# Kernel tuning notes

Hardware: AMD Instinct MI355X
Metric: run time of the kernel (lower is better)

Reference implementation:

```python
"""Hybrid interleaved decoder trunk: DEPTH pre-RMSNorm residual layers whose token mixer
cycles (layer i uses mixer i mod 3) retention -> chunked causal gMLP -> forgetting attention,
each followed by a dense SwiGLU FFN. All mixers are causal.

Inputs: x (BATCH, SEQ, D_MODEL) float32, positions (BATCH, SEQ) int32, and per-mixer
parameter stacks whose leading axis counts the layers that use that mixer.
Output: (BATCH, SEQ, D_MODEL).
"""
import jax
import jax.numpy as jnp
from jax import lax

D_MODEL = 2048
BATCH = 2
SEQ = 4096
DEPTH = 4

N_MIXERS = 3
CHUNK = 128
EPS = 1e-6

RET_HEADS = 8
RET_DK = D_MODEL // RET_HEADS
RET_DV = 2 * D_MODEL // RET_HEADS
RET_IN = 2 * RET_HEADS * RET_DK + 2 * RET_HEADS * RET_DV
ROPE_BASE = 10000.0

GMLP_DFFN = 6 * D_MODEL
GMLP_HALF = GMLP_DFFN // 2
GMLP_GROUPS = 8
GMLP_GW = GMLP_HALF // GMLP_GROUPS

FOX_HEADS = 16
FOX_HD = D_MODEL // FOX_HEADS
FOX_IN = 4 * FOX_HEADS * FOX_HD + FOX_HEADS

FFN_HIDDEN = -(-8 * D_MODEL // (3 * 256)) * 256

N_RET = (DEPTH + N_MIXERS - 1) // N_MIXERS
N_GMLP = (DEPTH + N_MIXERS - 2) // N_MIXERS
N_FOX = DEPTH // N_MIXERS


def rms_norm(x, g):
    xf = x.astype(jnp.float32)
    y = xf * lax.rsqrt(jnp.mean(xf * xf, axis=-1, keepdims=True) + EPS)
    return (y * g.astype(jnp.float32)).astype(x.dtype)


def standardize(x):
    xf = x.astype(jnp.float32)
    xc = xf - jnp.mean(xf, axis=-1, keepdims=True)
    return xc * lax.rsqrt(jnp.mean(xc * xc, axis=-1, keepdims=True) + EPS)


def rotary(t, positions):
    half = t.shape[-1] // 2
    inv_freq = ROPE_BASE ** (-jnp.arange(half, dtype=jnp.float32) / half)
    ang = positions.astype(jnp.float32)[:, :, None, None] * inv_freq
    cos, sin = jnp.cos(ang), jnp.sin(ang)
    t1, t2 = t[..., :half], t[..., half:]
    return jnp.concatenate([t1 * cos - t2 * sin, t2 * cos + t1 * sin], axis=-1)


def retention_mixer(h, positions, w_in, gn_g, w_out):
    """Multi-scale retention, chunkwise-recurrent form."""
    f32 = jnp.float32
    B, S, _ = h.shape
    H, dk, dv, C = RET_HEADS, RET_DK, RET_DV, CHUNK
    nc = S // C
    proj = h @ w_in
    q, k, v, g = jnp.split(proj, [H * dk, 2 * H * dk, 2 * H * dk + H * dv], axis=-1)
    q = rotary(q.astype(f32).reshape(B, S, H, dk), positions)
    k = rotary(k.astype(f32).reshape(B, S, H, dk), positions) * (dk ** -0.5)
    v = v.astype(f32).reshape(B, S, H, dv)

    def to_chunks(t):
        return t.reshape(B, nc, C, H, t.shape[-1]).transpose(1, 0, 3, 2, 4)

    log_gamma = jnp.log1p(-jnp.exp2(-5.0 - jnp.arange(H, dtype=f32)))
    idx = jnp.arange(C, dtype=f32)
    dist = idx[:, None] - idx[None, :]
    decay_in = jnp.where(dist >= 0,
                         jnp.exp(jnp.maximum(dist, 0.0)[None] * log_gamma[:, None, None]),
                         0.0)
    q_decay = jnp.exp((idx + 1.0)[None, :] * log_gamma[:, None])[..., None]
    k_decay = jnp.exp((C - 1.0 - idx)[None, :] * log_gamma[:, None])[..., None]
    chunk_decay = jnp.exp(C * log_gamma)[:, None, None]

    def step(state, xs):
        qi, ki, vi = xs
        scores = jnp.einsum('bhnd,bhmd->bhnm', qi, ki) * decay_in
        inner = jnp.einsum('bhnm,bhme->bhne', scores, vi)
        cross = jnp.einsum('bhnd,bhde->bhne', qi, state) * q_decay
        state = state * chunk_decay + jnp.einsum('bhmd,bhme->bhde', ki * k_decay, vi)
        return state, inner + cross

    state0 = jnp.zeros((B, H, dk, dv), f32)
    _, o = lax.scan(step, state0, (to_chunks(q), to_chunks(k), to_chunks(v)))
    o = o.transpose(1, 0, 3, 2, 4).reshape(B, S, H, dv)
    o = standardize(o).reshape(B, S, H * dv) * gn_g.astype(f32)
    y = jax.nn.silu(g.astype(f32)) * o
    return y.astype(h.dtype) @ w_out


def gmlp_mixer(h, w_in, ln_g, ln_b, w_s, b_s, w_out):
    """Spatial gating u * (W_s v + b) with causal 128x128 W_s per channel group, per chunk."""
    f32 = jnp.float32
    B, S, _ = h.shape
    G, gw, C = GMLP_GROUPS, GMLP_GW, CHUNK
    nc = S // C
    z = jax.nn.gelu(h @ w_in, approximate=False)
    u, v = jnp.split(z, 2, axis=-1)
    v = (standardize(v) * ln_g.astype(f32) + ln_b.astype(f32)).astype(h.dtype)
    v = v.reshape(B, nc, C, G, gw)
    w_causal = jnp.tril(w_s)
    mixed = jnp.einsum('gts,bnsgc->bntgc', w_causal, v) + b_s.T[None, None, :, :, None]
    y = u * mixed.reshape(B, S, GMLP_HALF)
    return y @ w_out


def fox_mixer(h, w_in, b_f, qn_g, kn_g, w_out):
    """Forgetting attention: softmax(q.k/sqrt(d) + c_t - c_s), c = cumsum log sigmoid forget gate."""
    f32 = jnp.float32
    B, S, _ = h.shape
    H, hd, C = FOX_HEADS, FOX_HD, CHUNK
    D = H * hd
    nb = S // C
    proj = h @ w_in
    q, k, v, g, f_logit = jnp.split(proj, [D, 2 * D, 3 * D, 4 * D], axis=-1)
    q = rms_norm(q.reshape(B, S, H, hd), qn_g).astype(f32)
    k = rms_norm(k.reshape(B, S, H, hd), kn_g).astype(f32)
    v = v.reshape(B, S, H, hd).astype(f32)
    log_f = jax.nn.log_sigmoid(f_logit.astype(f32) + b_f.astype(f32))
    c = jnp.cumsum(log_f, axis=1)
    scale = hd ** -0.5
    q_blocks = q.reshape(B, nb, C, H, hd).transpose(1, 0, 3, 2, 4)
    c_blocks = c.reshape(B, nb, C, H).transpose(1, 0, 3, 2)
    k_all = k.transpose(0, 2, 1, 3)
    v_all = v.transpose(0, 2, 1, 3)
    c_keys = c.transpose(0, 2, 1)
    key_pos = jnp.arange(S)

    def attend_block(args):
        qi, ci, bi = args
        q_pos = bi * C + jnp.arange(C)
        logits = (jnp.einsum('bhqd,bhkd->bhqk', qi, k_all) * scale
                  + (ci[..., :, None] - c_keys[:, :, None, :]))
        logits = jnp.where(key_pos[None, :] <= q_pos[:, None], logits, -jnp.inf)
        p = jax.nn.softmax(logits, axis=-1)
        return jnp.einsum('bhqk,bhkd->bhqd', p, v_all)

    o = lax.map(attend_block, (q_blocks, c_blocks, jnp.arange(nb)))
    o = o.transpose(1, 0, 3, 2, 4).reshape(B, S, D)
    y = jax.nn.sigmoid(g.astype(f32)) * o
    return y.astype(h.dtype) @ w_out


def swiglu(h, w_gate, w_up, w_down):
    return (jax.nn.silu(h @ w_gate) * (h @ w_up)) @ w_down


def _normal(key, shape, scale):
    return jax.random.normal(key, shape, jnp.float32) * scale


def setup_inputs(seed: int = 0) -> dict:
    key = jax.random.key(seed)
    ks = jax.random.split(key, 24)
    D = D_MODEL
    out_scale = (2.0 * DEPTH) ** -0.5
    return {
        "x": _normal(ks[0], (BATCH, SEQ, D), 1.0),
        "positions": jnp.broadcast_to(jnp.arange(SEQ, dtype=jnp.int32), (BATCH, SEQ)),
        "mix_norm_g": 1.0 + _normal(ks[1], (DEPTH, D), 0.1),
        "ffn_norm_g": 1.0 + _normal(ks[2], (DEPTH, D), 0.1),
        "ret_w_in": _normal(ks[3], (N_RET, D, RET_IN), D ** -0.5),
        "ret_gn_g": 1.0 + _normal(ks[4], (N_RET, RET_HEADS * RET_DV), 0.1),
        "ret_w_out": _normal(ks[5], (N_RET, RET_HEADS * RET_DV, D), (RET_HEADS * RET_DV) ** -0.5 * out_scale),
        "gmlp_w_in": _normal(ks[6], (N_GMLP, D, GMLP_DFFN), D ** -0.5),
        "gmlp_ln_g": 1.0 + _normal(ks[7], (N_GMLP, GMLP_HALF), 0.1),
        "gmlp_ln_b": _normal(ks[8], (N_GMLP, GMLP_HALF), 0.1),
        "gmlp_w_s": _normal(ks[9], (N_GMLP, GMLP_GROUPS, CHUNK, CHUNK), 0.5 * CHUNK ** -0.5),
        "gmlp_b_s": 1.0 + _normal(ks[10], (N_GMLP, GMLP_GROUPS, CHUNK), 0.1),
        "gmlp_w_out": _normal(ks[11], (N_GMLP, GMLP_HALF, D), GMLP_HALF ** -0.5 * out_scale),
        "fox_w_in": _normal(ks[12], (N_FOX, D, FOX_IN), D ** -0.5),
        "fox_b_f": jax.random.uniform(ks[13], (N_FOX, FOX_HEADS), jnp.float32, 1.0, 5.0),
        "fox_qn_g": 1.0 + _normal(ks[14], (N_FOX, FOX_HD), 0.1),
        "fox_kn_g": 1.0 + _normal(ks[15], (N_FOX, FOX_HD), 0.1),
        "fox_w_out": _normal(ks[16], (N_FOX, D, D), D ** -0.5 * out_scale),
        "ffn_w_gate": _normal(ks[17], (DEPTH, D, FFN_HIDDEN), D ** -0.5),
        "ffn_w_up": _normal(ks[18], (DEPTH, D, FFN_HIDDEN), D ** -0.5),
        "ffn_w_down": _normal(ks[19], (DEPTH, FFN_HIDDEN, D), FFN_HIDDEN ** -0.5 * out_scale),
    }


def reference(x, positions, mix_norm_g, ffn_norm_g,
              ret_w_in, ret_gn_g, ret_w_out,
              gmlp_w_in, gmlp_ln_g, gmlp_ln_b, gmlp_w_s, gmlp_b_s, gmlp_w_out,
              fox_w_in, fox_b_f, fox_qn_g, fox_kn_g, fox_w_out,
              ffn_w_gate, ffn_w_up, ffn_w_down):
    for i in range(DEPTH):
        kind, j = i % N_MIXERS, i // N_MIXERS
        h = rms_norm(x, mix_norm_g[i])
        if kind == 0:
            y = retention_mixer(h, positions, ret_w_in[j], ret_gn_g[j], ret_w_out[j])
        elif kind == 1:
            y = gmlp_mixer(h, gmlp_w_in[j], gmlp_ln_g[j], gmlp_ln_b[j],
                           gmlp_w_s[j], gmlp_b_s[j], gmlp_w_out[j])
        else:
            y = fox_mixer(h, fox_w_in[j], fox_b_f[j], fox_qn_g[j], fox_kn_g[j], fox_w_out[j])
        x = x + y
        h = rms_norm(x, ffn_norm_g[i])
        x = x + swiglu(h, ffn_w_gate[i], ffn_w_up[i], ffn_w_down[i])
    return x
```

## Files before the change

kernel.hip:

```cpp
#include <hip/hip_runtime.h>
#include <cstdio>
#include <cstdint>
#include <cmath>
namespace pg8 {
#define PG8_LAS __attribute__((address_space(3)))
typedef unsigned short bf16_t;
typedef short bf16x8 __attribute__((ext_vector_type(8)));
typedef float f32x4 __attribute__((ext_vector_type(4)));
typedef unsigned u32x4 __attribute__((ext_vector_type(4)));
constexpr int BM = 256, BK = 64, HALF = 128, HTB = HALF * BK * 2  , STAGE_BYTES = 8 * HTB, NXCD = 8, WGM = 8;

__host__ __device__ __forceinline__ int lds_byte(int r, int c) { const int st = (r >> 4) * 2 + (c >> 5), rr = r & 15, cc = c & 31, ob = rr * 64 + cc * 2; return st * 1024 + (ob ^ (((ob >> 9) & 1) << 5)); }
__host__ __device__ __forceinline__ void stage_rc(int b, int& R, int& C) { const int st = b / 1024, sb = b % 1024, swz = sb ^ (((sb >> 9) & 1) << 5); R = (st >> 1) * 16 + swz / 64; C = (st & 1) * 32 + (swz % 64) / 2; }
__host__ __device__ __forceinline__ int perm32(int rho) { const int n = rho >> 4, i = rho & 15; return 8 * (i >> 2) + 4 * n + (i & 3); }

struct Unit { int pm, pn; };
struct Gemm { const bf16_t* A; const bf16_t* Bt; int M, N, K; };

struct StaticOrder {
    int nM, nN, nwg, G, c;
    __host__ __device__ void init(int M, int N, int G_, int c_) { nM = M / BM; nN = N / BM; nwg = nM * nN; G = G_; c = c_; }
    __host__ __device__ bool next(int i, Unit& u) const {
        const long L = (long)i * G + c; if (L >= nwg) return false;
        int wgid = (int)L; { const int q = nwg / NXCD, r = nwg % NXCD, xcd = wgid % NXCD, off = wgid / NXCD; wgid = (xcd < r ? xcd * (q + 1) : r * (q + 1) + (xcd - r) * q) + off; }
// ... 251 lines not shown
            PG8_LDB(B0, 1, 0); PG8_SCHED; PG8_LDA(At, 1, 0); PG8_STAGE(PG8_SA(0, 1), a2 + hstep, voffA);
            PG8_WAIT_L(8); PG8_BAR; PG8_WAIT_L(0); PG8_MMA(0, 0, At, B0); PG8_BAR; PG8_SCHED;
            PG8_LDB(B1, 1, 1); PG8_STAGE(PG8_SB(1, 0), b3, voffB);
            PG8_BAR; PG8_WAIT_L(0); PG8_MMA(0, 1, At, B1); PG8_BAR;
            PG8_LDA(At, 1, 1); PG8_STAGE(PG8_SA(1, 0), a3, voffA);
            PG8_BAR; PG8_WAIT_L(0); PG8_MMA(1, 0, At, B0); PG8_BAR; PG8_SCHED;
            PG8_STAGE(PG8_SB(1, 1), b3 + hstep, voffB);
            PG8_WAIT_V(6); PG8_BAR; PG8_MMA(1, 1, At, B1); PG8_BAR;
            }
        }
        if constexpr (ALIGN_EPI) { if (wr == 0) PG8_BAR; }
        if constexpr (!Epi::AFTER_DRAIN) { E(acc, cur, wr, wc, fr, fq); S.done(cur); }
        if (!has_next) break;
#pragma unroll
        for (int a = 0; a < 2; ++a)
#pragma unroll
            for (int b = 0; b < 2; ++b)
#pragma unroll
                for (int m = 0; m < 4; ++m)
#pragma unroll
                    for (int n = 0; n < 2; ++n) acc[a][b][m][n] = (f32x4){0.f, 0.f, 0.f, 0.f};
        cur = nxt; cA = nA; cB = nB; ++ui;
        if constexpr (ALIGN_EPI) { if (wr == 1) PG8_BAR; }
    }
    PG8_WAIT_V(0);
    if constexpr (!ALIGN_EPI) { if (wr == 0) PG8_BAR; }
    PG8_BAR;
    if constexpr (Epi::AFTER_DRAIN) { E.fused(acc, cur, wr, wc, fr, fq, lds, wid, lane); S.done(cur); }
#undef PG8_SA
#undef PG8_SB
#undef PG8_STAGE
#undef PG8_LDA
#undef PG8_LDB
#undef PG8_MMA
#undef PG8_WAIT_V
#undef PG8_WAIT_L
#undef PG8_BAR
#undef PG8_SCHED
}
}

#ifndef PG8_SP2
#define PG8_SP2 true
#endif
#ifndef PG8_ALIGN
#define PG8_ALIGN true
#endif
constexpr int NWAVES = 8, NTHR = 512;
#ifndef MK_N_LAUNCHES
#define MK_N_LAUNCHES 1
#endif
constexpr int N_PHASES = 25;
constexpr int N_LAUNCHES = MK_N_LAUNCHES;
static_assert(N_LAUNCHES == 1 || N_LAUNCHES == N_PHASES, "MK_N_LAUNCHES is 1 or 25");

constexpr int BATCH = 2, SEQ = 4096, DM = 2048, M = BATCH * SEQ, DEPTH = 4;
constexpr int RET_N = 12288, GM_N = 12288, GM_HALF = 6144, FOX_LD = 8208, FOX_N = 8192, FFN_H = 5632, FFN_N2 = 2 * FFN_H;
constexpr float EPS = 1e-6f;
constexpr float LOG2E = 1.4426950408889634f;

constexpr size_t MiB = (size_t)1 << 20;
constexpr size_t WS_CTL = 0, CTL_ZERO_BYTES = 1 * MiB;
constexpr size_t WS_W_RET_IN = 1 * MiB, SZ_W_RET_IN = 48 * MiB;
constexpr size_t WS_W_RET_OUT = 97 * MiB, SZ_W_RET_OUT = 16 * MiB;
constexpr size_t WS_W_GM_IN = 129 * MiB, WS_W_GM_OUT = 177 * MiB, WS_W_FOX_IN = 201 * MiB, WS_W_FOX_OUT = 233 * MiB;
constexpr size_t WS_W_GU = 241 * MiB, SZ_W_GU = 44 * MiB;
constexpr size_t WS_W_DN = 417 * MiB, SZ_W_DN = 22 * MiB;
constexpr size_t WS_ROPE_C = 505 * MiB, WS_ROPE_S = 509 * MiB;
constexpr size_t WS_H = 513 * MiB;
constexpr size_t WS_A = 545 * MiB;
constexpr size_t WS_B = 737 * MiB;
constexpr size_t WS_C = 833 * MiB;
constexpr size_t WS_MISC = 897 * MiB, WS_RSP = 913 * MiB, WS_END = 921 * MiB;
constexpr size_t MISC_PART = 0, MISC_RSTAT = 8 * MiB, MISC_LF = 9 * MiB;
constexpr int CW_BAR = 4096;

constexpr int RING_OFF = 0, RING_BYTES = 131072;
constexpr int LDSCTL_OFF = RING_BYTES, MISC_OFF = LDSCTL_OFF + 320;
constexpr int RSTAB_OFF = LDSCTL_OFF + 1024;
constexpr int LDS_BYTES = 147456;
static_assert(MISC_OFF + 128 <= LDS_BYTES, "LDS map");

#define GAS __attribute__((address_space(1)))
#define LAS __attribute__((address_space(3)))
typedef unsigned short bf16;
typedef unsigned v4u __attribute__((ext_vector_type(4)));
typedef unsigned v2u __attribute__((ext_vector_type(2)));
typedef float f32x4 __attribute__((ext_vector_type(4)));
typedef float f32x2 __attribute__((ext_vector_type(2)));
typedef short bf16x8 __attribute__((ext_vector_type(8)));
typedef short s16x4 __attribute__((ext_vector_type(4)));
typedef GAS unsigned gu32;
typedef LAS unsigned char* ldsp;
#define RLX_AGENT __ATOMIC_RELAXED, __HIP_MEMORY_SCOPE_AGENT
#define LDS_WAIT() asm volatile("s_waitcnt lgkmcnt(0)" ::: "memory")
using pg8::cvtpk;
__device__ __forceinline__ float bflo(unsigned w) { return __uint_as_float(w << 16); }
__device__ __forceinline__ float bfhi(unsigned w) { return __uint_as_float(w & 0xffff0000u); }
#define MFMA16(a, b, c) __builtin_amdgcn_mfma_f32_16x16x32_bf16((a), (b), (c), 0, 0, 0)
__device__ __forceinline__ bf16x8 frag_row(const ldsp tile, int RS, int lane) { return *(const LAS bf16x8*)(tile + (lane & 15) * RS + (lane >> 4) * 16); }
typedef short v4i16_t __attribute__((ext_vector_type(4)));
__device__ __forceinline__ s16x4 vtr(const ldsp p) { return __builtin_bit_cast(s16x4, __builtin_amdgcn_ds_read_tr16_b64_v4i16((LAS v4i16_t*)p)); }
__device__ __forceinline__ bf16x8 frag_tr(const ldsp tile, int RS, int lane) {
    const ldsp a = tile + (8 * (lane >> 4) + ((lane & 15) >> 2)) * RS + 8 * (lane & 3);
    const s16x4 lo = vtr(a), hi = vtr(a + 4 * RS);
    return (bf16x8){lo[0], lo[1], lo[2], lo[3], hi[0], hi[1], hi[2], hi[3]};
}
// ... 78 lines not shown
    for (int o = 1; o < 64; o <<= 1) v += __shfl_xor(v, o);
    return v;
}
__device__ __forceinline__ float log_sigmoid(float z) { return fminf(z, 0.f) - log1pf(expf(-fabsf(z))); }

__device__ __forceinline__ void transpose_job(Frame& F, const float* W, int K, int ld, int ncols, bf16* WT, int ilv, const float* gvec) {
    LAS float* scr = (LAS float*)(F.lds + RING_OFF + F.wave * 16384);
    const int gw = F.vcu * NWAVES + F.wave, NGW = F.G * NWAVES, lane = F.lane;
    const int nblk = ncols / 32, nitems = (K / 64) * nblk;
    for (int it = gw; it < nitems; it += NGW) {
        const int kb = it / nblk, nb = it % nblk, k0 = 64 * kb, n0 = 32 * nb;
        const int drow0 = ilv == 0 ? n0 : ((n0 >> 7) * 256 + (n0 & 127) + (ilv == 2 ? 128 : 0));
#pragma unroll 8
        for (int i = 0; i < 32; ++i) { const int kk = 2 * i + (lane >> 5); scr[kk * 33 + (lane & 31)] = W[(size_t)(k0 + kk) * ld + n0 + (lane & 31)]; }
        LDS_WAIT(); asm volatile("" ::: "memory");
        const int c = lane & 7;
        f32x4 ga = {1.f, 1.f, 1.f, 1.f}, gb = {1.f, 1.f, 1.f, 1.f};
        if (gvec) { ga = *(const f32x4*)(gvec + k0 + 8 * c); gb = *(const f32x4*)(gvec + k0 + 8 * c + 4); }
#pragma unroll
        for (int j = 0; j < 4; ++j) { const int n = (lane >> 3) + 8 * j; const LAS float* s = scr + (8 * c) * 33 + n;
            v4u o; o.x = cvtpk(s[0 * 33] * ga[0], s[1 * 33] * ga[1]); o.y = cvtpk(s[2 * 33] * ga[2], s[3 * 33] * ga[3]); o.z = cvtpk(s[4 * 33] * gb[0], s[5 * 33] * gb[1]); o.w = cvtpk(s[6 * 33] * gb[2], s[7 * 33] * gb[3]);
            *(GAS v4u*)(WT + (size_t)(drow0 + n) * K + k0 + 8 * c) = o; }
        LDS_WAIT(); asm volatile("" ::: "memory");
    }
}
__device__ __forceinline__ void p0_prologue(Frame& F, const void* const* in, unsigned char* ws) {
    const float* mixg = (const float*)in[2]; const float* ffng = (const float*)in[3];
    for (int j = 0; j < 2; ++j) {
        transpose_job(F, (const float*)in[4] + (size_t)j * DM * RET_N, DM, RET_N, RET_N, (bf16*)(ws + WS_W_RET_IN + j * SZ_W_RET_IN), 0, mixg + (size_t)(3 * j) * DM);
        transpose_job(F, (const float*)in[6] + (size_t)j * 4096 * DM, 4096, DM, DM, (bf16*)(ws + WS_W_RET_OUT + j * SZ_W_RET_OUT), 0, nullptr);
    }
    transpose_job(F, (const float*)in[7], DM, GM_N, GM_N, (bf16*)(ws + WS_W_GM_IN), 0, mixg + DM);
    transpose_job(F, (const float*)in[12], GM_HALF, DM, DM, (bf16*)(ws + WS_W_GM_OUT), 0, nullptr);
    transpose_job(F, (const float*)in[13], DM, FOX_LD, FOX_N, (bf16*)(ws + WS_W_FOX_IN), 0, mixg + 2 * DM);
    transpose_job(F, (const float*)in[17], DM, DM, DM, (bf16*)(ws + WS_W_FOX_OUT), 0, nullptr);
    for (int i = 0; i < DEPTH; ++i) {
        transpose_job(F, (const float*)in[18] + (size_t)i * DM * FFN_H, DM, FFN_H, FFN_H, (bf16*)(ws + WS_W_GU + i * SZ_W_GU), 1, ffng + (size_t)i * DM);
        transpose_job(F, (const float*)in[19] + (size_t)i * DM * FFN_H, DM, FFN_H, FFN_H, (bf16*)(ws + WS_W_GU + i * SZ_W_GU), 2, ffng + (size_t)i * DM);
        transpose_job(F, (const float*)in[20] + (size_t)i * FFN_H * DM, FFN_H, DM, DM, (bf16*)(ws + WS_W_DN + i * SZ_W_DN), 0, nullptr);
    }
    { const float* x = (const float*)in[0]; bf16* xb = (bf16*)(ws + WS_H); float* rss = (float*)(ws + WS_RSP);
      const int gw = F.vcu * NWAVES + F.wave, NGW = F.G * NWAVES, lane = F.lane;
      for (int m = gw; m < M; m += NGW) { const f32x4* xr = (const f32x4*)(x + (size_t)m * DM) + lane; v2u* o8 = (v2u*)(xb + (size_t)m * DM) + lane; float ss = 0.f;
#pragma unroll
          for (int j = 0; j < 8; ++j) { const f32x4 v = xr[64 * j]; ss += (v.x * v.x + v.y * v.y) + (v.z * v.z + v.w * v.w); v2u w; w.x = cvtpk(v.x, v.y); w.y = cvtpk(v.z, v.w); o8[64 * j] = w; }
          ss = wave_sum(ss); if (lane < 32) rss[(size_t)m * 32 + lane] = lane == 0 ? ss : 0.f; } }
    { const int* pos = (const int*)in[1]; float* cs = (float*)(ws + WS_ROPE_C); float* sn = (float*)(ws + WS_ROPE_S);
      const int gid = F.vcu * NTHR + F.tid, i = gid & 127, step = (F.G * NTHR) >> 7;
      const double invf = exp2(-(double)i * (13.287712379549449 / 128.0));
      for (int r = gid >> 7; r < M; r += step) { const double ang = (double)pos[r] * invf; const double rr = ang - 6.283185307179586 * rint(ang * 0.15915494309189535);
          const float a = (float)rr; cs[(size_t)r * 128 + i] = cosf(a); sn[(size_t)r * 128 + i] = sinf(a); } }
}

__device__ __forceinline__ void ret_core_phase(Frame& F, const bf16* q, const bf16* k, const bf16* v, bf16* o) {
    constexpr int RSQ = 272, RSV = 80, RSS = 528;
    const ldsp LQ = F.lds, LK = F.lds + 34816, LV = F.lds + 69632, LV2 = F.lds + 79872, LST = F.lds + 90112;
    const int tid = F.tid, lane = F.lane, w = F.wave, g4 = lane >> 4, l15 = lane & 15;
    for (int unit = F.vcu; unit < 256; unit += F.G) {
        const int bh = unit >> 4, es = unit & 15, h = bh & 7, b = bh >> 3, e0 = es * 32;
        const float lg2 = log1pf(-exp2f(-5.0f - (float)h)) * LOG2E;
        const float cd = exp2f(128.0f * lg2);
        f32x4 st[2][2];
#pragma unroll
        for (int a = 0; a < 2; ++a)
#pragma unroll
            for (int t = 0; t < 2; ++t) st[a][t] = (f32x4){0.f, 0.f, 0.f, 0.f};
        __syncthreads();
        for (int i = tid; i < 16896 / 4; i += NTHR) ((LAS unsigned*)LST)[i] = 0u;
        v4u pq[4], pk[4], pv;
        const size_t rb0 = (size_t)bh * SEQ;
#define RC_LD_QK(cc, dd) do { _Pragma("unroll") for (int ps = 0; ps < 4; ++ps) { const int r_ = ps * 32 + (tid >> 4), c_ = tid & 15; \
            pq[ps] = *(const v4u*)(q + (rb0 + (cc) * 128 + r_) * 256 + (dd) * 128 + c_ * 8); pk[ps] = *(const v4u*)(k + (rb0 + (cc) * 128 + r_) * 256 + (dd) * 128 + c_ * 8); } } while (0)
#define RC_ST_QK() do { _Pragma("unroll") for (int ps = 0; ps < 4; ++ps) { const int r_ = ps * 32 + (tid >> 4), c_ = tid & 15; \
            *(LAS v4u*)(LQ + r_ * RSQ + c_ * 16) = pq[ps]; *(LAS v4u*)(LK + r_ * RSQ + c_ * 16) = pk[ps]; } } while (0)
#define RC_LD_V(cc) do { pv = *(const v4u*)(v + (rb0 + (cc) * 128 + (tid >> 2)) * 512 + e0 + (tid & 3) * 8); } while (0)
        RC_LD_V(0); RC_LD_QK(0, 0);
        for (int ci = 0; ci < 32; ++ci) {
            __syncthreads();
            { const int r = tid >> 2, c = tid & 3; const v4u vv = pv;
              *(LAS v4u*)(LV + r * RSV + c * 16) = vv;
              const float kd = exp2f((float)(127 - r) * lg2); v4u v2;
              v2.x = cvtpk(bflo(vv.x) * kd, bfhi(vv.x) * kd); v2.y = cvtpk(bflo(vv.y) * kd, bfhi(vv.y) * kd); v2.z = cvtpk(bflo(vv.z) * kd, bfhi(vv.z) * kd); v2.w = cvtpk(bflo(vv.w) * kd, bfhi(vv.w) * kd);
              *(LAS v4u*)(LV2 + r * RSV + c * 16) = v2; }
            f32x4 S[8], cr[2];
#pragma unroll
            for (int t = 0; t < 8; ++t) S[t] = (f32x4){0.f, 0.f, 0.f, 0.f};
            cr[0] = (f32x4){0.f, 0.f, 0.f, 0.f}; cr[1] = (f32x4){0.f, 0.f, 0.f, 0.f};
#pragma unroll
            for (int dh = 0; dh < 2; ++dh) {
                RC_ST_QK();
                if (dh == 0) RC_LD_QK(ci, 1);
                else if (ci + 1 < 32) { RC_LD_V(ci + 1); RC_LD_QK(ci + 1, 0); }
                __syncthreads();
#pragma unroll
                for (int ks = 0; ks < 4; ++ks) {
                    const bf16x8 a = frag_row(LQ + (16 * w) * RSQ + ks * 64, RSQ, lane);
#pragma unroll
                    for (int t = 0; t < 8; ++t) S[t] = MFMA16(a, frag_row(LK + (16 * t) * RSQ + ks * 64, RSQ, lane), S[t]);
#pragma unroll
                    for (int t = 0; t < 2; ++t) cr[t] = MFMA16(a, frag_row(LST + (16 * t) * RSS + (dh * 128 + ks * 32) * 2, RSS, lane), cr[t]);
                }
#pragma unroll
                for (int t = 0; t < 2; ++t) st[dh][t] = st[dh][t] * cd;
#pragma unroll
                for (int ks = 0; ks < 4; ++ks) {
                    const bf16x8 a = frag_tr(LK + (32 * ks) * RSQ + (16 * w) * 2, RSQ, lane);
#pragma unroll
                    for (int t = 0; t < 2; ++t) st[dh][t] = MFMA16(a, frag_tr(LV2 + (32 * ks) * RSV + (16 * t) * 2, RSV, lane), st[dh][t]);
                }
                __syncthreads();
#pragma unroll
                for (int t = 0; t < 2; ++t) { v2u pk2; pk2.x = cvtpk(st[dh][t][0], st[dh][t][1]); pk2.y = cvtpk(st[dh][t][2], st[dh][t][3]);
                    *(LAS v2u*)(LST + (16 * t + l15) * RSS + (dh * 128 + 16 * w + 4 * g4) * 2) = pk2; }
            }
#pragma unroll
            for (int t = 0; t < 8; ++t)
#pragma unroll
                for (int r = 0; r < 4; ++r) { const int n = 16 * w + 4 * g4 + r, mm = 16 * t + l15;
                    const float p = n >= mm ? S[t][r] * exp2f((float)(n - mm) * lg2) : 0.f;
                    *(LAS unsigned short*)(LQ + n * RSQ + mm * 2) = (unsigned short)(cvtpk(p, 0.f) & 0xffffu); }
            f32x4 in[2]; in[0] = (f32x4){0.f, 0.f, 0.f, 0.f}; in[1] = (f32x4){0.f, 0.f, 0.f, 0.f};
#pragma unroll
            for (int ks = 0; ks < 4; ++ks) {
                const bf16x8 a = frag_row(LQ + (16 * w) * RSQ + ks * 64, RSQ, lane);
#pragma unroll
                for (int t = 0; t < 2; ++t) in[t] = MFMA16(a, frag_tr(LV + (32 * ks) * RSV + (16 * t) * 2, RSV, lane), in[t]);
            }
#pragma unroll
            for (int r = 0; r < 4; ++r) { const int n = 16 * w + 4 * g4 + r; const float qd = exp2f((float)(n + 1) * lg2);
                bf16* orow = o + ((size_t)b * SEQ + ci * 128 + n) * 4096 + h * 512 + e0 + l15;
#pragma unroll
                for (int t = 0; t < 2; ++t) orow[16 * t] = (bf16)(cvtpk(in[t][r] + cr[t][r] * qd, 0.f) & 0xffffu); }
        }
    }
}

#undef RC_LD_QK
#undef RC_ST_QK
#undef RC_LD_V
__device__ __forceinline__ void ret_gn_phase(Frame& F, const bf16* o, const bf16* g, const float* gn, bf16* y) {
    const int lane = F.lane, gw = F.vcu * NWAVES + F.wave, NGW = F.G * NWAVES;
    for (int it = gw; it < M * 8; it += NGW) {
        const int row = it >> 3, h = it & 7; const size_t off = (size_t)row * 4096 + h * 512 + lane * 8;
        const v4u ov = *(const v4u*)(o + off), gv = *(const v4u*)(g + off);
        float x[8] = {bflo(ov.x), bfhi(ov.x), bflo(ov.y), bfhi(ov.y), bflo(ov.z), bfhi(ov.z), bflo(ov.w), bfhi(ov.w)};
        float gg[8] = {bflo(gv.x), bfhi(gv.x), bflo(gv.y), bfhi(gv.y), bflo(gv.z), bfhi(gv.z), bflo(gv.w), bfhi(gv.w)};
        float s = 0.f;
#pragma unroll
        for (int e = 0; e < 8; ++e) s += x[e];
        const float mean = wave_sum(s) * (1.0f / 512.0f); float qv = 0.f;
#pragma unroll
        for (int e = 0; e < 8; ++e) { x[e] -= mean; qv += x[e] * x[e]; }
        const float rstd = 1.0f / sqrtf(wave_sum(qv) * (1.0f / 512.0f) + EPS);
        const f32x4 g0 = *(const f32x4*)(gn + h * 512 + lane * 8), g1 = *(const f32x4*)(gn + h * 512 + lane * 8 + 4);
        float r[8];
#pragma unroll
        for (int e = 0; e < 8; ++e) { const float gw_ = e < 4 ? g0[e & 3] : g1[e & 3]; r[e] = x[e] * rstd * gw_ * (gg[e] * pg8::fast_sigmoid(gg[e])); }
        v4u w; w.x = cvtpk(r[0], r[1]); w.y = cvtpk(r[2], r[3]); w.z = cvtpk(r[4], r[5]); w.w = cvtpk(r[6], r[7]);
        *(v4u*)(y + off) = w;
    }
}

__device__ __forceinline__ void gm_stat_phase(Frame& F, const f32x2* part, f32x2* rstat) {
    const int lane = F.lane, gw = F.vcu * NWAVES + F.wave, NGW = F.G * NWAVES;
    for (int row = gw; row < M; row += NGW) {
        float s = 0.f, ss = 0.f;
        if (lane < 48) { const f32x4 p = *(const f32x4*)(part + (size_t)row * 96 + lane * 2); s = p.x + p.z; ss = p.y + p.w; }
        s = wave_sum(s); ss = wave_sum(ss);
        const float mean = s * (1.0f / GM_HALF), var = fmaxf(ss * (1.0f / GM_HALF) - mean * mean, 0.f);
        if (lane == 0) rstat[row] = (f32x2){mean, 1.0f / sqrtf(var + EPS)};
    }
}
__device__ __forceinline__ void gm_spatial_phase(Frame& F, const bf16* u, const bf16* v, const f32x2* rstat, const float* lng, const float* lnb, const float* wsp, const float* bsp, bf16* y) {
    constexpr int RSW = 272, RSN = 528;
    const ldsp LW = F.lds, LN = F.lds + 34816;
    const int tid = F.tid, lane = F.lane, w = F.wave, g4 = lane >> 4, l15 = lane & 15;
    for (int unit = F.vcu; unit < 1536; unit += F.G) {
        const int cs = unit % 3, gg = (unit / 3) & 7, ch = unit / 24, row0 = ch * 128, col0 = gg * 768 + cs * 256;
        __syncthreads();
#pragma unroll
        for (int ps = 0; ps < 8; ++ps) { const int id = ps * NTHR + tid, t = id >> 5, s4 = (id & 31) * 4;
            f32x4 wv = *(const f32x4*)(wsp + ((size_t)gg * 128 + t) * 128 + s4);
#pragma unroll
            for (int e = 0; e < 4; ++e) if (s4 + e > t) wv[e] = 0.f;
            v2u pk; pk.x = cvtpk(wv[0], wv[1]); pk.y = cvtpk(wv[2], wv[3]);
            *(LAS v2u*)(LW + t * RSW + s4 * 2) = pk; }
#pragma unroll
        for (int ps = 0; ps < 8; ++ps) { const int id = ps * NTHR + tid, r = id >> 5, c8 = (id & 31) * 8;
            const v4u vv = *(const v4u*)(v + (size_t)(row0 + r) * GM_HALF + col0 + c8); const f32x2 rs = rstat[row0 + r];
            const f32x4 ga = *(const f32x4*)(lng + col0 + c8), gb = *(const f32x4*)(lng + col0 + c8 + 4), ba = *(const f32x4*)(lnb + col0 + c8), bb = *(const f32x4*)(lnb + col0 + c8 + 4);
            v4u o;
            o.x = cvtpk((bflo(vv.x) - rs.x) * rs.y * ga[0] + ba[0], (bfhi(vv.x) - rs.x) * rs.y * ga[1] + ba[1]);
// ... 177 lines not shown
    }
#undef FA_LOAD
#undef FA_STORE
}
#ifndef R_RET_CORE
#define R_RET_CORE 1
#endif
#ifndef R_RET_GN
#define R_RET_GN 1
#endif
#ifndef R_GM_SP
#define R_GM_SP 1
#endif
#ifndef R_FOX_ATTN
#define R_FOX_ATTN 1
#endif
#ifndef R_FOX_PREP
#define R_FOX_PREP 1
#endif
#ifndef R_PRO
#define R_PRO 1
#endif

struct Args { const void* in[21]; float* out; unsigned char* ws; int ph_lo, ph_hi, li, pad; };
#define IN(k) (lo <= (k) && (k) < hi)
#define SEAM(k) do { if (N_LAUNCHES == 1 && IN(k) && IN((k) + 1)) xcd_barrier(bar); } while (0)
template <int L>
__device__ __forceinline__ void layer_body(Frame& F, const Args& args, const XcdBarrier& bar, const int lo, const int hi) {
    unsigned char* ws = args.ws;
    constexpr int kind = L % 3, j = L / 3, pb = 1 + 6 * L;
    float* xo = args.out;
    bf16* XB = (bf16*)(ws + WS_H);
    bf16* A0 = (bf16*)(ws + WS_A); bf16* B0 = (bf16*)(ws + WS_B); bf16* C0 = (bf16*)(ws + WS_C);
    unsigned char* misc = ws + WS_MISC;
    float* rss = (float*)(ws + WS_RSP);
    PG8_LAS float* rtab = (PG8_LAS float*)(F.lds + RSTAB_OFF);
    if (IN(pb + 0)) {
        if (kind == 0) {
            pg8::Gemm g{XB, (const bf16*)(ws + WS_W_RET_IN + j * SZ_W_RET_IN), M, RET_N, DM}; pg8::RsOrder S; S.init(M, RET_N, F.G, (int)blockIdx.x); S.rs = rss + (size_t)(2 * L) * M * 32; S.tab = rtab; S.pend = 0.f; S.nready = 0;
            pg8::EpiRetIn E{A0, A0 + (size_t)M * 2048, A0 + (size_t)M * 4096, A0 + (size_t)M * 8192, (const float*)(ws + WS_ROPE_C), (const float*)(ws + WS_ROPE_S), rtab, 0};
            pg8::gemm_phase<pg8::EpiRetIn, pg8::RsOrder, PG8_ALIGN, PG8_SP2>(F.lds + RING_OFF, g, S, E);
        } else if (kind == 1) {
            pg8::Gemm g{XB, (const bf16*)(ws + WS_W_GM_IN), M, GM_N, DM}; pg8::RsOrder S; S.init(M, GM_N, F.G, (int)blockIdx.x); S.rs = rss + (size_t)(2 * L) * M * 32; S.tab = rtab; S.pend = 0.f; S.nready = 0;
            pg8::EpiGeluUV E{A0, A0 + (size_t)M * GM_HALF, (pg8::f32x2v*)(misc + MISC_PART), rtab, 0};
            pg8::gemm_phase<pg8::EpiGeluUV, pg8::RsOrder, PG8_ALIGN, PG8_SP2>(F.lds + RING_OFF, g, S, E);
        } else {
            pg8::Gemm g{XB, (const bf16*)(ws + WS_W_FOX_IN), M, FOX_N, DM}; pg8::RsOrder S; S.init(M, FOX_N, F.G, (int)blockIdx.x); S.rs = rss + (size_t)(2 * L) * M * 32; S.tab = rtab; S.pend = 0.f; S.nready = 0;
            pg8::EpiFoxIn E{A0, (size_t)M * 2048, rtab, 0};
            pg8::gemm_phase<pg8::EpiFoxIn, pg8::RsOrder, PG8_ALIGN, PG8_SP2>(F.lds + RING_OFF, g, S, E);
        }
    }
    SEAM(pb + 0);
    if (IN(pb + 1)) {
        if (kind == 0) { for (int rep_ = 0; rep_ < R_RET_CORE; ++rep_) ret_core_phase(F, A0, A0 + (size_t)M * 2048, A0 + (size_t)M * 4096, B0); }
        else if (kind == 1) { gm_stat_phase(F, (const f32x2*)(misc + MISC_PART), (f32x2*)(misc + MISC_RSTAT)); }
        else { for (int rep_ = 0; rep_ < R_FOX_PREP; ++rep_) fox_prep_phase(F, A0, A0 + (size_t)M * 8192, (const float*)args.in[15], (const float*)args.in[16],
                              XB, rss + (size_t)(2 * L) * M * 32, (const float*)args.in[2] + (size_t)L * DM, (const float*)args.in[13], (const float*)args.in[14], (float*)(misc + MISC_LF)); }
    }
    SEAM(pb + 1);
    if (IN(pb + 2)) {
        if (kind == 0) { for (int rep_ = 0; rep_ < R_RET_GN; ++rep_) ret_gn_phase(F, B0, A0 + (size_t)M * 8192, (const float*)args.in[5] + (size_t)j * 4096, C0); }
        else if (kind == 1) { for (int rep_ = 0; rep_ < R_GM_SP; ++rep_) gm_spatial_phase(F, A0, A0 + (size_t)M * GM_HALF, (const f32x2*)(misc + MISC_RSTAT), (const float*)args.in[8], (const float*)args.in[9], (const float*)args.in[10], (const float*)args.in[11], B0); }
        else { for (int rep_ = 0; rep_ < R_FOX_ATTN; ++rep_) fox_attn_phase(F, A0 + (size_t)M * 8192, A0 + (size_t)M * 10240, A0 + (size_t)M * 4096, A0 + (size_t)M * 6144, (const float*)(misc + MISC_LF), B0); }
    }
    SEAM(pb + 2);
    if (IN(pb + 3)) {
        const bf16* Ain = kind == 0 ? C0 : B0; constexpr int K = kind == 0 ? 4096 : (kind == 1 ? GM_HALF : DM);
        const bf16* Wt = kind == 0 ? (const bf16*)(ws + WS_W_RET_OUT + j * SZ_W_RET_OUT) : (kind == 1 ? (const bf16*)(ws + WS_W_GM_OUT) : (const bf16*)(ws + WS_W_FOX_OUT));
        pg8::Gemm g{Ain, Wt, M, DM, K}; pg8::StaticOrder S; S.init(M, DM, F.G, (int)blockIdx.x);
        pg8::EpiRes<L == 0, false> E{(const float*)args.in[0], nullptr, XB, rss + (size_t)(2 * L + 1) * M * 32, DM};
        pg8::gemm_phase<pg8::EpiRes<L == 0, false>, pg8::StaticOrder, PG8_ALIGN, PG8_SP2>(F.lds + RING_OFF, g, S, E);
    }
    SEAM(pb + 3);
    if (IN(pb + 4)) {
        pg8::Gemm g{XB, (const bf16*)(ws + WS_W_GU + L * SZ_W_GU), M, FFN_N2, DM}; pg8::RsOrder S; S.init(M, FFN_N2, F.G, (int)blockIdx.x); S.rs = rss + (size_t)(2 * L + 1) * M * 32; S.tab = rtab; S.pend = 0.f; S.nready = 0;
        pg8::EpiSwiglu E{A0, FFN_H, rtab, 0};
        pg8::gemm_phase<pg8::EpiSwiglu, pg8::RsOrder, PG8_ALIGN, PG8_SP2>(F.lds + RING_OFF, g, S, E);
    }
    SEAM(pb + 4);
    if (IN(pb + 5)) {
        pg8::Gemm g{A0, (const bf16*)(ws + WS_W_DN + L * SZ_W_DN), M, DM, FFN_H}; pg8::StaticOrder S; S.init(M, DM, F.G, (int)blockIdx.x);
        pg8::EpiRes<false, L + 1 == DEPTH> E{nullptr, xo, XB, rss + (size_t)((2 * L + 2) & 7) * M * 32, DM};
        pg8::gemm_phase<pg8::EpiRes<false, L + 1 == DEPTH>, pg8::StaticOrder, PG8_ALIGN, PG8_SP2>(F.lds + RING_OFF, g, S, E);
    }
    SEAM(pb + 5);
}
__global__ void __launch_bounds__(NWAVES * 64, 2) trunk_fwd(Args args) {
    extern __shared__ __attribute__((aligned(16))) unsigned char lds[];
    Frame F;
    F.lds = (ldsp)lds;
    F.MISC = (volatile LAS unsigned*)(F.lds + MISC_OFF);
    F.tid = threadIdx.x; F.lane = F.tid & 63; F.wave = __builtin_amdgcn_readfirstlane(F.tid >> 6);
    F.G = gridDim.x; { const int bx = blockIdx.x; F.vcu = (F.G % 8 == 0) ? (bx % 8) * (F.G / 8) + bx / 8 : bx; }
    F.ctl = (gu32*)(args.ws + WS_CTL);
    for (int u = F.tid; u < (LDS_BYTES - LDSCTL_OFF) / 4; u += NWAVES * 64) ((LAS unsigned*)(F.lds + LDSCTL_OFF))[u] = 0u;
    __syncthreads();
    XcdBarrier bar; bar.bar = (unsigned*)(F.ctl + CW_BAR); bar.x = 0; bar.st = nullptr;
    if (N_LAUNCHES == 1) bar = xcd_barrier_post((unsigned*)(F.ctl + CW_BAR), F.MISC + 8);
    const int lo = args.ph_lo, hi = args.ph_hi;
    if (IN(0)) for (int rep_ = 0; rep_ < R_PRO; ++rep_) p0_prologue(F, args.in, args.ws);
    SEAM(0);
    layer_body<0>(F, args, bar, lo, hi); layer_body<1>(F, args, bar, lo, hi); layer_body<2>(F, args, bar, lo, hi); layer_body<3>(F, args, bar, lo, hi);
}
#undef IN
#undef SEAM

extern "C" void kernel_launch(void* const* d_in, const int* in_sizes, int n_in, void* d_out, int out_size, void* d_ws, size_t ws_size, hipStream_t stream) {
// ... 24 lines not shown
```

Measured before the change: 5.074 ms.

## Precompute retention intra-chunk decay matrix in a separate phase before recurrent core

```diff
diff --git a/kernel.hip b/kernel.hip
--- a/kernel.hip
+++ b/kernel.hip
@@ -327,7 +327,7 @@
 #endif
 constexpr int N_PHASES = 25;
 constexpr int N_LAUNCHES = MK_N_LAUNCHES;
-static_assert(N_LAUNCHES == 1 || N_LAUNCHES == N_PHASES, "MK_N_LAUNCHES is 1 or 25");
+static_assert(N_LAUNCHES == 1, "this build runs as ONE launch (the retention mixer has a grid barrier inside its phase)");
 
 constexpr int BATCH = 2, SEQ = 4096, DM = 2048, M = BATCH * SEQ, DEPTH = 4;
 constexpr int RET_N = 12288, GM_N = 12288, GM_HALF = 6144, FOX_LD = 8208, FOX_N = 8192, FFN_H = 5632, FFN_N2 = 2 * FFN_H;
@@ -512,14 +512,55 @@
           const float a = (float)rr; cs[(size_t)r * 128 + i] = cosf(a); sn[(size_t)r * 128 + i] = sinf(a); } }
 }
 
-__device__ __forceinline__ void ret_core_phase(Frame& F, const bf16* q, const bf16* k, const bf16* v, bf16* o) {
+__device__ __forceinline__ void ret_p_phase(Frame& F, const bf16* q, const bf16* k, bf16* P) {
+    constexpr int RSQ = 272;
+    const ldsp LQ = F.lds, LK = F.lds + 34816;
+    const int tid = F.tid, lane = F.lane, w = F.wave, g4 = lane >> 4, l15 = lane & 15;
+    for (int unit = F.vcu; unit < 512; unit += F.G) {
+        const int bh = unit >> 5, ci = unit & 31, h = bh & 7;
+        const float lg2 = log1pf(-exp2f(-5.0f - (float)h)) * LOG2E;
+        const size_t rowbase = (size_t)bh * SEQ + ci * 128;
+        v4u pq[4], pk[4];
+#define RP_LD(dd) do { _Pragma("unroll") for (int ps = 0; ps < 4; ++ps) { const int r_ = ps * 32 + (tid >> 4), c_ = tid & 15; \
+            pq[ps] = *(const v4u*)(q + (rowbase + r_) * 256 + (dd) * 128 + c_ * 8); pk[ps] = *(const v4u*)(k + (rowbase + r_) * 256 + (dd) * 128 + c_ * 8); } } while (0)
+        RP_LD(0);
+        f32x4 S[8];
+#pragma unroll
+        for (int t = 0; t < 8; ++t) S[t] = (f32x4){0.f, 0.f, 0.f, 0.f};
+#pragma unroll
+        for (int dh = 0; dh < 2; ++dh) {
+            __syncthreads();
+#pragma unroll
+            for (int ps = 0; ps < 4; ++ps) { const int r_ = ps * 32 + (tid >> 4), c_ = tid & 15; *(LAS v4u*)(LQ + r_ * RSQ + c_ * 16) = pq[ps]; *(LAS v4u*)(LK + r_ * RSQ + c_ * 16) = pk[ps]; }
+            if (dh == 0) RP_LD(1);
+            __syncthreads();
+#pragma unroll
+            for (int ks = 0; ks < 4; ++ks) { const bf16x8 a = frag_row(LQ + (16 * w) * RSQ + ks * 64, RSQ, lane);
+#pragma unroll
+                for (int t = 0; t < 8; ++t) S[t] = MFMA16(a, frag_row(LK + (16 * t) * RSQ + ks * 64, RSQ, lane), S[t]); }
+        }
+#undef RP_LD
+#pragma unroll
+        for (int t = 0; t < 8; ++t)
+#pragma unroll
+            for (int r = 0; r < 4; ++r) { const int n = 16 * w + 4 * g4 + r, mm = 16 * t + l15;
+                const float pv_ = n >= mm ? S[t][r] * exp2f((float)(n - mm) * lg2) : 0.f;
+                *(LAS unsigned short*)(LQ + n * RSQ + mm * 2) = (unsigned short)(cvtpk(pv_, 0.f) & 0xffffu); }
+        bf16* Pw = P + (((size_t)bh * 32 + ci) * 128 + 16 * w) * 128;
+#pragma unroll
+        for (int i = 0; i < 4; ++i) { const int row = lane >> 2, ch = (lane & 3) + 4 * i;
+            *(v4u*)(Pw + row * 128 + ch * 8) = *(const LAS v4u*)(LQ + (16 * w + row) * RSQ + ch * 16); }
+    }
+}
+__device__ __forceinline__ void ret_core_phase(Frame& F, const bf16* q, const bf16* k, const bf16* v, const bf16* P, bf16* o) {
     constexpr int RSQ = 272, RSV = 80, RSS = 528;
-    const ldsp LQ = F.lds, LK = F.lds + 34816, LV = F.lds + 69632, LV2 = F.lds + 79872, LST = F.lds + 90112;
+    const ldsp LK0 = F.lds, LK1 = F.lds + 34816, LV = F.lds + 69632, LV2 = F.lds + 79872, LST = F.lds + 90112;
     const int tid = F.tid, lane = F.lane, w = F.wave, g4 = lane >> 4, l15 = lane & 15;
     for (int unit = F.vcu; unit < 256; unit += F.G) {
         const int bh = unit >> 4, es = unit & 15, h = bh & 7, b = bh >> 3, e0 = es * 32;
         const float lg2 = log1pf(-exp2f(-5.0f - (float)h)) * LOG2E;
         const float cd = exp2f(128.0f * lg2);
+        const size_t rb0 = (size_t)bh * SEQ;
         f32x4 st[2][2];
 #pragma unroll
         for (int a = 0; a < 2; ++a)
@@ -527,77 +568,61 @@
             for (int t = 0; t < 2; ++t) st[a][t] = (f32x4){0.f, 0.f, 0.f, 0.f};
         __syncthreads();
         for (int i = tid; i < 16896 / 4; i += NTHR) ((LAS unsigned*)LST)[i] = 0u;
-        v4u pq[4], pk[4], pv;
-        const size_t rb0 = (size_t)bh * SEQ;
-#define RC_LD_QK(cc, dd) do { _Pragma("unroll") for (int ps = 0; ps < 4; ++ps) { const int r_ = ps * 32 + (tid >> 4), c_ = tid & 15; \
-            pq[ps] = *(const v4u*)(q + (rb0 + (cc) * 128 + r_) * 256 + (dd) * 128 + c_ * 8); pk[ps] = *(const v4u*)(k + (rb0 + (cc) * 128 + r_) * 256 + (dd) * 128 + c_ * 8); } } while (0)
-#define RC_ST_QK() do { _Pragma("unroll") for (int ps = 0; ps < 4; ++ps) { const int r_ = ps * 32 + (tid >> 4), c_ = tid & 15; \
-            *(LAS v4u*)(LQ + r_ * RSQ + c_ * 16) = pq[ps]; *(LAS v4u*)(LK + r_ * RSQ + c_ * 16) = pk[ps]; } } while (0)
-#define RC_LD_V(cc) do { pv = *(const v4u*)(v + (rb0 + (cc) * 128 + (tid >> 2)) * 512 + e0 + (tid & 3) * 8); } while (0)
-        RC_LD_V(0); RC_LD_QK(0, 0);
+        v4u pk[8], pv; bf16x8 qf[8], pf[4];
+#define RC_LD_KV(cc) do { _Pragma("unroll") for (int ps = 0; ps < 8; ++ps) { const int id_ = ps * NTHR + tid; pk[ps] = *(const v4u*)(k + (rb0 + (cc) * 128 + (id_ >> 5)) * 256 + (id_ & 31) * 8); } \
+            pv = *(const v4u*)(v + (rb0 + (cc) * 128 + (tid >> 2)) * 512 + e0 + (tid & 3) * 8); } while (0)
+#define RC_LD_QP(cc) do { _Pragma("unroll") for (int ks = 0; ks < 8; ++ks) qf[ks] = *(const bf16x8*)(q + (rb0 + (cc) * 128 + 16 * w + l15) * 256 + ks * 32 + 8 * g4); \
+            _Pragma("unroll") for (int ks = 0; ks < 4; ++ks) pf[ks] = *(const bf16x8*)(P + (((size_t)bh * 32 + (cc)) * 128 + 16 * w + l15) * 128 + ks * 32 + 8 * g4); } while (0)
+        RC_LD_KV(0); RC_LD_QP(0);
         for (int ci = 0; ci < 32; ++ci) {
+            const ldsp LSc = LST + (ci & 1) * 16896, LSn = LST + ((ci + 1) & 1) * 16896;
             __syncthreads();
+#pragma unroll
+            for (int ps = 0; ps < 8; ++ps) { const int id_ = ps * NTHR + tid, r_ = id_ >> 5, c_ = id_ & 31;
+                *(LAS v4u*)(((c_ & 16) ? LK1 : LK0) + r_ * RSQ + (c_ & 15) * 16) = pk[ps]; }
             { const int r = tid >> 2, c = tid & 3; const v4u vv = pv;
               *(LAS v4u*)(LV + r * RSV + c * 16) = vv;
               const float kd = exp2f((float)(127 - r) * lg2); v4u v2;
               v2.x = cvtpk(bflo(vv.x) * kd, bfhi(vv.x) * kd); v2.y = cvtpk(bflo(vv.y) * kd, bfhi(vv.y) * kd); v2.z = cvtpk(bflo(vv.z) * kd, bfhi(vv.z) * kd); v2.w = cvtpk(bflo(vv.w) * kd, bfhi(vv.w) * kd);
               *(LAS v4u*)(LV2 + r * RSV + c * 16) = v2; }
-            f32x4 S[8], cr[2];
-#pragma unroll
-            for (int t = 0; t < 8; ++t) S[t] = (f32x4){0.f, 0.f, 0.f, 0.f};
-            cr[0] = (f32x4){0.f, 0.f, 0.f, 0.f}; cr[1] = (f32x4){0.f, 0.f, 0.f, 0.f};
+            if (ci + 1 < 32) RC_LD_KV(ci + 1);
+            __syncthreads();
+            f32x4 cr[2], in[2];
+            cr[0] = (f32x4){0.f, 0.f, 0.f, 0.f}; cr[1] = (f32x4){0.f, 0.f, 0.f, 0.f}; in[0] = (f32x4){0.f, 0.f, 0.f, 0.f}; in[1] = (f32x4){0.f, 0.f, 0.f, 0.f};
+#pragma unroll
+            for (int ks = 0; ks < 8; ++ks)
+#pragma unroll
+                for (int t = 0; t < 2; ++t) cr[t] = MFMA16(qf[ks], frag_row(LSc + (16 * t) * RSS + (ks * 32) * 2, RSS, lane), cr[t]);
+#pragma unroll
+            for (int ks = 0; ks < 4; ++ks)
+#pragma unroll
+                for (int t = 0; t < 2; ++t) in[t] = MFMA16(pf[ks], frag_tr(LV + (32 * ks) * RSV + (16 * t) * 2, RSV, lane), in[t]);
 #pragma unroll
             for (int dh = 0; dh < 2; ++dh) {
-                RC_ST_QK();
-                if (dh == 0) RC_LD_QK(ci, 1);
-                else if (ci + 1 < 32) { RC_LD_V(ci + 1); RC_LD_QK(ci + 1, 0); }
-                __syncthreads();
+#pragma unroll
+                for (int t = 0; t < 2; ++t) st[dh][t] = st[dh][t] * cd;
 #pragma unroll
                 for (int ks = 0; ks < 4; ++ks) {
-                    const bf16x8 a = frag_row(LQ + (16 * w) * RSQ + ks * 64, RSQ, lane);
-#pragma unroll
-                    for (int t = 0; t < 8; ++t) S[t] = MFMA16(a, frag_row(LK + (16 * t) * RSQ + ks * 64, RSQ, lane), S[t]);
-#pragma unroll
-                    for (int t = 0; t < 2; ++t) cr[t] = MFMA16(a, frag_row(LST + (16 * t) * RSS + (dh * 128 + ks * 32) * 2, RSS, lane), cr[t]);
-                }
-#pragma unroll
-                for (int t = 0; t < 2; ++t) st[dh][t] = st[dh][t] * cd;
-#pragma unroll
-                for (int ks = 0; ks < 4; ++ks) {
-                    const bf16x8 a = frag_tr(LK + (32 * ks) * RSQ + (16 * w) * 2, RSQ, lane);
+                    const bf16x8 a = frag_tr((dh ? LK1 : LK0) + (32 * ks) * RSQ + (16 * w) * 2, RSQ, lane);
 #pragma unroll
                     for (int t = 0; t < 2; ++t) st[dh][t] = MFMA16(a, frag_tr(LV2 + (32 * ks) * RSV + (16 * t) * 2, RSV, lane), st[dh][t]);
                 }
-                __syncthreads();
 #pragma unroll
                 for (int t = 0; t < 2; ++t) { v2u pk2; pk2.x = cvtpk(st[dh][t][0], st[dh][t][1]); pk2.y = cvtpk(st[dh][t][2], st[dh][t][3]);
-                    *(LAS v2u*)(LST + (16 * t + l15) * RSS + (dh * 128 + 16 * w + 4 * g4) * 2) = pk2; }
-            }
-#pragma unroll
-            for (int t = 0; t < 8; ++t)
-#pragma unroll
-                for (int r = 0; r < 4; ++r) { const int n = 16 * w + 4 * g4 + r, mm = 16 * t + l15;
-                    const float p = n >= mm ? S[t][r] * exp2f((float)(n - mm) * lg2) : 0.f;
-                    *(LAS unsigned short*)(LQ + n * RSQ + mm * 2) = (unsigned short)(cvtpk(p, 0.f) & 0xffffu); }
-            f32x4 in[2]; in[0] = (f32x4){0.f, 0.f, 0.f, 0.f}; in[1] = (f32x4){0.f, 0.f, 0.f, 0.f};
-#pragma unroll
-            for (int ks = 0; ks < 4; ++ks) {
-                const bf16x8 a = frag_row(LQ + (16 * w) * RSQ + ks * 64, RSQ, lane);
-#pragma unroll
-                for (int t = 0; t < 2; ++t) in[t] = MFMA16(a, frag_tr(LV + (32 * ks) * RSV + (16 * t) * 2, RSV, lane), in[t]);
+                    *(LAS v2u*)(LSn + (16 * t + l15) * RSS + (dh * 128 + 16 * w + 4 * g4) * 2) = pk2; }
             }
 #pragma unroll
             for (int r = 0; r < 4; ++r) { const int n = 16 * w + 4 * g4 + r; const float qd = exp2f((float)(n + 1) * lg2);
                 bf16* orow = o + ((size_t)b * SEQ + ci * 128 + n) * 4096 + h * 512 + e0 + l15;
 #pragma unroll
                 for (int t = 0; t < 2; ++t) orow[16 * t] = (bf16)(cvtpk(in[t][r] + cr[t][r] * qd, 0.f) & 0xffffu); }
+            if (ci + 1 < 32) RC_LD_QP(ci + 1);
         }
-    }
-}
-
-#undef RC_LD_QK
-#undef RC_ST_QK
-#undef RC_LD_V
+#undef RC_LD_KV
+#undef RC_LD_QP
+    }
+}
+
 __device__ __forceinline__ void ret_gn_phase(Frame& F, const bf16* o, const bf16* g, const float* gn, bf16* y) {
     const int lane = F.lane, gw = F.vcu * NWAVES + F.wave, NGW = F.G * NWAVES;
     for (int it = gw; it < M * 8; it += NGW) {
@@ -881,7 +906,10 @@
     }
     SEAM(pb + 0);
     if (IN(pb + 1)) {
-        if (kind == 0) { for (int rep_ = 0; rep_ < R_RET_CORE; ++rep_) ret_core_phase(F, A0, A0 + (size_t)M * 2048, A0 + (size_t)M * 4096, B0); }
+        if (kind == 0) { bf16* Pb = B0 + (size_t)M * 4096;
+            ret_p_phase(F, A0, A0 + (size_t)M * 2048, Pb);
+            if (N_LAUNCHES == 1) xcd_barrier(bar);
+            for (int rep_ = 0; rep_ < R_RET_CORE; ++rep_) ret_core_phase(F, A0, A0 + (size_t)M * 2048, A0 + (size_t)M * 4096, Pb, B0); }
         else if (kind == 1) { gm_stat_phase(F, (const f32x2*)(misc + MISC_PART), (f32x2*)(misc + MISC_RSTAT)); }
         else { for (int rep_ = 0; rep_ < R_FOX_PREP; ++rep_) fox_prep_phase(F, A0, A0 + (size_t)M * 8192, (const float*)args.in[15], (const float*)args.in[16],
                               XB, rss + (size_t)(2 * L) * M * 32, (const float*)args.in[2] + (size_t)L * DM, (const float*)args.in[13], (const float*)args.in[14], (float*)(misc + MISC_LF)); }
```

Result: faster. 4.919 ms (-3.0%).
